# Kernel optimization log

Measured on AMD Instinct MI355X. Metric: run time of the kernel, lower is better.

Reference implementation:

```python
import jax, jax.numpy as jnp
from jax import lax

D_MODEL = 1024
BATCH = 32
SEQ = 2048
DEPTH = 4

MEM_LEN = 256
POOL_WIDTH = D_MODEL // 4
POOL_GROUPS = 4
POOL_WINDOWS = (2, 4, 8, 16)
HEAD_DIM = 64
ATTN_WIDTH = 3 * D_MODEL // 8
ATTN_HEADS = ATTN_WIDTH // HEAD_DIM
DILATED_PATTERNS = ((128, 1), (512, 4), (2048, 16))
ATTN_BLOCK = 128
LRU_WIDTH = 3 * D_MODEL // 8
LRU_BLOCKS = 6
LRU_CONV = 4
LRU_C = 8.0
MIX_WIDTH = POOL_WIDTH + ATTN_WIDTH + LRU_WIDTH
IN_WIDTH = POOL_WIDTH + 3 * ATTN_WIDTH + 2 * LRU_WIDTH
MEM_HEADS = 4
MEM_HEAD_DIM = D_MODEL // MEM_HEADS
D_FF = 2816
FFN_CONV = 3
EPS = 1e-6


def rmsnorm(x, g):
    xf = x.astype(jnp.float32)
    xf = xf * lax.rsqrt(jnp.mean(xf * xf, axis=-1, keepdims=True) + EPS)
    return (xf * g.astype(jnp.float32)).astype(x.dtype)


def causal_dwconv(x, w, b):
    K = w.shape[0]
    S = x.shape[1]
    xp = jnp.pad(x, ((0, 0), (K - 1, 0), (0, 0)))
    out = b
    for k in range(K):
        out = out + w[k] * xp[:, K - 1 - k:K - 1 - k + S]
    return out


def alibi_slopes(n):
    return jnp.asarray([2.0 ** (-8.0 * (h + 1) / n) for h in range(n)], dtype=jnp.float32)


def pool_mixer(u, pool_w, pool_scale):
    B, S, _ = u.shape
    gw = POOL_WIDTH // POOL_GROUPS
    uf = u.astype(jnp.float32)
    csum = jnp.cumsum(uf, axis=1)
    cp = jnp.concatenate([jnp.zeros_like(csum[:, :1]), csum], axis=1)
    outs = []
    for g, w in enumerate(POOL_WINDOWS):
        sl = slice(g * gw, (g + 1) * gw)
        end = cp[:, 1:, sl]
        start = jnp.concatenate([jnp.zeros((B, w - 1, gw), jnp.float32), cp[:, :S - w + 1, sl]], axis=1)
        count = jnp.minimum(jnp.arange(1, S + 1), w).astype(jnp.float32)[None, :, None]
        outs.append((end - start) / count - uf[:, :, sl])
    pooled = jnp.stack(outs, axis=2)
    mixed = jnp.einsum('bsgc,gcd->bsgd', pooled, pool_w.astype(jnp.float32)).reshape(B, S, POOL_WIDTH)
    return (mixed * pool_scale.astype(jnp.float32)).astype(u.dtype)


def sliding_window_attn(q, k, v, slopes_step, window):
    N, L, H, hd = q.shape
    Q = ATTN_BLOCK
    nb = -(-L // Q)
    Lp = nb * Q
    pad = ((0, 0), (0, Lp - L), (0, 0), (0, 0))
    q, k, v = jnp.pad(q, pad), jnp.pad(k, pad), jnp.pad(v, pad)
    qb = q.reshape(N, nb, Q, H, hd)

    def with_prev(t):
        cur = t.reshape(N, nb, Q, H, hd)
        prev = jnp.concatenate([jnp.zeros_like(cur[:, :1]), cur[:, :-1]], axis=1)
        return jnp.concatenate([prev, cur], axis=2)

    kb, vb = with_prev(k), with_prev(v)
    s = jnp.einsum('nbqhd,nbkhd->nbhqk', qb, kb) * (hd ** -0.5)
    dist = Q + jnp.arange(Q)[:, None] - jnp.arange(2 * Q)[None, :]
    key_pos = jnp.arange(nb)[:, None] * Q - Q + jnp.arange(2 * Q)[None, :]
    valid = ((dist >= 0) & (dist <= window))[None, :, :] & (key_pos >= 0)[:, None, :]
    s = s - slopes_step[:, None, None] * dist.astype(jnp.float32)
    s = jnp.where(valid[None, :, None], s, -jnp.inf)
    m = jnp.max(s, axis=-1, keepdims=True)
    p = jnp.exp(s - m)
    den = jnp.sum(p, axis=-1, keepdims=True)
    o = jnp.einsum('nbhqk,nbkhd->nbqhd', p, vb) / jnp.transpose(den, (0, 1, 3, 2, 4))
    lse = jnp.transpose((m + jnp.log(den))[..., 0], (0, 1, 3, 2))
    return o.reshape(N, Lp, H, hd)[:, :L], lse.reshape(N, Lp, H)[:, :L]


def dilated_attention(q, k, v, slopes):
    B, S, H, hd = q.shape
    outs, lses = [], []
    for window, d in DILATED_PATTERNS:
        L = S // d

        def to_sub(t):
            return t.reshape(B, L, d, H, hd).transpose(0, 2, 1, 3, 4).reshape(B * d, L, H, hd)

        o, lse = sliding_window_attn(to_sub(q), to_sub(k), to_sub(v), slopes * d, window // d)
        outs.append(o.reshape(B, d, L, H, hd).transpose(0, 2, 1, 3, 4).reshape(B, S, H, hd))
        lses.append(lse.reshape(B, d, L, H).transpose(0, 2, 1, 3).reshape(B, S, H))
    wts = jax.nn.softmax(jnp.stack(lses, axis=0), axis=0)
    return jnp.sum(wts[..., None] * jnp.stack(outs, axis=0), axis=0)


def rg_lru(x, w_a, b_a, w_x, b_x, lam):
    B, S, C = x.shape
    xb = x.reshape(B, S, LRU_BLOCKS, C // LRU_BLOCKS)
    r = jax.nn.sigmoid(jnp.einsum('bsgc,gcd->bsgd', xb, w_a.astype(jnp.float32)).reshape(B, S, C) + b_a.astype(jnp.float32))
    i = jax.nn.sigmoid(jnp.einsum('bsgc,gcd->bsgd', xb, w_x.astype(jnp.float32)).reshape(B, S, C) + b_x.astype(jnp.float32))
    log_a = -LRU_C * r * jax.nn.softplus(-lam.astype(jnp.float32))
    a = jnp.exp(log_a)
    bterm = jnp.sqrt(-jnp.expm1(2.0 * log_a)) * (i * x)

    def combine(c1, c2):
        a1, b1 = c1
        a2, b2 = c2
        return a1 * a2, a2 * b1 + b2

    _, h = lax.associative_scan(combine, (a, bterm), axis=1)
    return h


def mixer_block(h, w_in, pool_w, pool_scale, q_gain, k_gain, lru_conv_w, lru_conv_b,
                lru_wa, lru_ba, lru_wx, lru_bx, lru_lambda, w_out, slopes):
    B, S, _ = h.shape
    P, A, R = POOL_WIDTH, ATTN_WIDTH, LRU_WIDTH
    proj = jnp.einsum('bsd,de->bse', h, w_in)
    u_pool, q, k, v, x_lru, y_lru = jnp.split(proj, [P, P + A, P + 2 * A, P + 3 * A, P + 3 * A + R], axis=-1)
    out_pool = pool_mixer(u_pool, pool_w, pool_scale)
    qh = rmsnorm(q.reshape(B, S, ATTN_HEADS, HEAD_DIM), q_gain).astype(jnp.float32)
    kh = rmsnorm(k.reshape(B, S, ATTN_HEADS, HEAD_DIM), k_gain).astype(jnp.float32)
    vh = v.reshape(B, S, ATTN_HEADS, HEAD_DIM).astype(jnp.float32)
    out_attn = dilated_attention(qh, kh, vh, slopes).reshape(B, S, A).astype(h.dtype)
    xc = causal_dwconv(x_lru, lru_conv_w, lru_conv_b).astype(jnp.float32)
    hr = rg_lru(xc, lru_wa, lru_ba, lru_wx, lru_bx, lru_lambda)
    out_lru = (hr * jax.nn.gelu(y_lru.astype(jnp.float32))).astype(h.dtype)
    mixed = jnp.concatenate([out_pool, out_attn, out_lru], axis=-1)
    return jnp.einsum('bse,ed->bsd', mixed, w_out)


def memory_attn(h, mem_n, w_q, w_kv, qg, kg, w_o):
    B, S, _ = h.shape
    M = mem_n.shape[1]
    q = rmsnorm(jnp.einsum('bsd,de->bse', h, w_q).reshape(B, S, MEM_HEADS, MEM_HEAD_DIM), qg)
    k, v = jnp.split(jnp.einsum('bmd,de->bme', mem_n, w_kv), 2, axis=-1)
    k = rmsnorm(k.reshape(B, M, MEM_HEADS, MEM_HEAD_DIM), kg)
    v = v.reshape(B, M, MEM_HEADS, MEM_HEAD_DIM)
    s = jnp.einsum('bshd,bmhd->bhsm', q.astype(jnp.float32), k.astype(jnp.float32)) * (MEM_HEAD_DIM ** -0.5)
    p = jax.nn.softmax(s, axis=-1)
    o = jnp.einsum('bhsm,bmhd->bshd', p, v.astype(jnp.float32)).reshape(B, S, D_MODEL).astype(h.dtype)
    return jnp.einsum('bse,ed->bsd', o, w_o)


def conv_ffn(h, w_up, conv_w, conv_b, w_down):
    g, u = jnp.split(jnp.einsum('bsd,df->bsf', h, w_up), 2, axis=-1)
    g = causal_dwconv(g, conv_w, conv_b)
    return jnp.einsum('bsf,fd->bsd', jax.nn.gelu(g) * u, w_down)


def setup_inputs(seed: int = 0) -> dict:
    key = jax.random.key(seed)
    ks = jax.random.split(key, 32)
    L = DEPTH
    gw = POOL_WIDTH // POOL_GROUPS
    bw = LRU_WIDTH // LRU_BLOCKS

    def nrm(k, shape, scale):
        return jax.random.normal(k, shape, jnp.float32) * scale

    a0 = jax.random.uniform(ks[14], (L, LRU_WIDTH), jnp.float32, 0.9, 0.999)
    return {
        'x': nrm(ks[0], (BATCH, SEQ, D_MODEL), 1.0),
        'mem': nrm(ks[1], (BATCH, MEM_LEN, D_MODEL), 1.0),
        'norm_mix': 1.0 + nrm(ks[2], (L, D_MODEL), 0.1),
        'w_in': nrm(ks[3], (L, D_MODEL, IN_WIDTH), D_MODEL ** -0.5),
        'pool_w': nrm(ks[4], (L, POOL_GROUPS, gw, gw), gw ** -0.5),
        'pool_scale': 1.0 + nrm(ks[5], (L, POOL_WIDTH), 0.1),
        'q_gain': 1.0 + nrm(ks[6], (L, HEAD_DIM), 0.1),
        'k_gain': 1.0 + nrm(ks[7], (L, HEAD_DIM), 0.1),
        'lru_conv_w': nrm(ks[8], (L, LRU_CONV, LRU_WIDTH), LRU_CONV ** -0.5),
        'lru_conv_b': nrm(ks[9], (L, LRU_WIDTH), 0.02),
        'lru_wa': nrm(ks[10], (L, LRU_BLOCKS, bw, bw), bw ** -0.5),
        'lru_ba': nrm(ks[11], (L, LRU_WIDTH), 0.02),
        'lru_wx': nrm(ks[12], (L, LRU_BLOCKS, bw, bw), bw ** -0.5),
        'lru_bx': nrm(ks[13], (L, LRU_WIDTH), 0.02),
        'lru_lambda': jnp.log(a0) - jnp.log1p(-a0),
        'w_out': nrm(ks[15], (L, MIX_WIDTH, D_MODEL), MIX_WIDTH ** -0.5),
        'norm_mem': 1.0 + nrm(ks[16], (L, D_MODEL), 0.1),
        'norm_memkv': 1.0 + nrm(ks[17], (L, D_MODEL), 0.1),
        'w_q_mem': nrm(ks[18], (L, D_MODEL, D_MODEL), D_MODEL ** -0.5),
        'w_kv_mem': nrm(ks[19], (L, D_MODEL, 2 * D_MODEL), D_MODEL ** -0.5),
        'mq_gain': 1.0 + nrm(ks[20], (L, MEM_HEAD_DIM), 0.1),
        'mk_gain': 1.0 + nrm(ks[21], (L, MEM_HEAD_DIM), 0.1),
        'w_o_mem': nrm(ks[22], (L, D_MODEL, D_MODEL), D_MODEL ** -0.5),
        'norm_ffn': 1.0 + nrm(ks[23], (L, D_MODEL), 0.1),
        'w_up': nrm(ks[24], (L, D_MODEL, 2 * D_FF), D_MODEL ** -0.5),
        'ffn_conv_w': nrm(ks[25], (L, FFN_CONV, D_FF), FFN_CONV ** -0.5),
        'ffn_conv_b': nrm(ks[26], (L, D_FF), 0.02),
        'w_down': nrm(ks[27], (L, D_FF, D_MODEL), D_FF ** -0.5),
    }


def reference(x, mem, norm_mix, w_in, pool_w, pool_scale, q_gain, k_gain, lru_conv_w, lru_conv_b,
              lru_wa, lru_ba, lru_wx, lru_bx, lru_lambda, w_out, norm_mem, norm_memkv, w_q_mem,
              w_kv_mem, mq_gain, mk_gain, w_o_mem, norm_ffn, w_up, ffn_conv_w, ffn_conv_b, w_down):
    slopes = alibi_slopes(ATTN_HEADS)
    h = x
    for l in range(DEPTH):
        h = h + mixer_block(rmsnorm(h, norm_mix[l]), w_in[l], pool_w[l], pool_scale[l], q_gain[l], k_gain[l],
                            lru_conv_w[l], lru_conv_b[l], lru_wa[l], lru_ba[l], lru_wx[l], lru_bx[l],
                            lru_lambda[l], w_out[l], slopes)
        h = h + memory_attn(rmsnorm(h, norm_mem[l]), rmsnorm(mem, norm_memkv[l]), w_q_mem[l], w_kv_mem[l],
                            mq_gain[l], mk_gain[l], w_o_mem[l])
        h = h + conv_ffn(rmsnorm(h, norm_ffn[l]), w_up[l], ffn_conv_w[l], ffn_conv_b[l], w_down[l])
    return h
```

## Files before the change

### kernel.hip

```cpp
#include <hip/hip_runtime.h>
#include <hip/hip_cooperative_groups.h>
#include <cstdio>
#include <cstdint>
namespace cg = cooperative_groups;
namespace pg8 {
#define PG8_LAS __attribute__((address_space(3)))
typedef unsigned short bf16_t;
typedef short bf16x8 __attribute__((ext_vector_type(8)));
typedef float f32x4 __attribute__((ext_vector_type(4)));
typedef unsigned u32x4 __attribute__((ext_vector_type(4)));
constexpr int BM = 256, BK = 64, HALF = 128, HTB = HALF * BK * 2  , STAGE_BYTES = 8 * HTB, NXCD = 8, WGM = 8;

__host__ __device__ __forceinline__ int lds_byte(int r, int c) { const int st = (r >> 4) * 2 + (c >> 5), rr = r & 15, cc = c & 31, ob = rr * 64 + cc * 2; return st * 1024 + (ob ^ (((ob >> 9) & 1) << 5)); }
__host__ __device__ __forceinline__ void stage_rc(int b, int& R, int& C) { const int st = b / 1024, sb = b % 1024, swz = sb ^ (((sb >> 9) & 1) << 5); R = (st >> 1) * 16 + swz / 64; C = (st & 1) * 32 + (swz % 64) / 2; }
__host__ __device__ __forceinline__ int perm32(int rho) { const int n = rho >> 4, i = rho & 15; return 8 * (i >> 2) + 4 * n + (i & 3); }

struct Unit { int pm, pn; };
struct Gemm { const bf16_t* A; const bf16_t* Bt; int M, N, K; };

struct StaticOrder {
    int nM, nN, nwg, G, c;
    __host__ __device__ void init(int M, int N, int G_, int c_) { nM = M / BM; nN = N / BM; nwg = nM * nN; G = G_; c = c_; }
    __host__ __device__ bool next(int i, Unit& u) const {
        const long L = (long)i * G + c; if (L >= nwg) return false;
        int wgid = (int)L; { const int q = nwg / NXCD, r = nwg % NXCD, xcd = wgid % NXCD, off = wgid / NXCD; wgid = (xcd < r ? xcd * (q + 1) : r * (q + 1) + (xcd - r) * q) + off; }
        const int nig = WGM * nN, gid = wgid / nig, fm = gid * WGM, gsz = (nM - fm) < WGM ? (nM - fm) : WGM;
        u.pm = fm + ((wgid % nig) % gsz); u.pn = (wgid % nig) / gsz; return true;
    }
    __device__ __forceinline__ void a_ready(const Unit&) const {}
    __device__ __forceinline__ void done(const Unit&) const {}
};

__device__ __forceinline__ unsigned cvt_pk_bf16(float lo, float hi) { unsigned r; asm volatile("v_cvt_pk_bf16_f32 %0, %1, %2" : "=v"(r) : "v"(lo), "v"(hi)); return r; }
typedef float f32x2 __attribute__((ext_vector_type(2)));
template <class Epi, class Sched, bool ALIGN_EPI = false, bool SP2 = false>
__device__ __forceinline__ void gemm_phase(int tid_in, PG8_LAS unsigned char* lds, const Gemm g, const Sched& S, const Epi& E) {
    int tid_ = tid_in; asm volatile("" : "+v"(tid_));
    const int tid = tid_, wid = __builtin_amdgcn_readfirstlane(tid >> 6), lane = tid & 63, wr = wid >> 2, wc = wid & 3, fr = lane & 15, fq = lane >> 4;
    const int K = g.K, nt = K / BK;
    unsigned voffA[2], voffB[2];
#pragma unroll
    for (int i = 0; i < 2; ++i) { int R, C; stage_rc(tid * 16 + i * 8192, R, C); const int Rb = Epi::PERM ? ((R & ~31) + perm32(R & 31)) : R;
        voffA[i] = (unsigned)(R * K + C) * 2u; voffB[i] = (unsigned)(Rb * K + C) * 2u; }
    const size_t kstep = (size_t)(BK * 2);
    const size_t hstep = (size_t)HALF * K * 2;
    const size_t tstep = 2 * hstep;
    const unsigned ldsw = (unsigned)wid * 1024u;
    const int aoff = lds_byte(wr * 64 + fr, fq * 8), boff = lds_byte(wc * 32 + fr, fq * 8);
#define PG8_SA(b, h) (((b) * 2 + (h)) * HTB)
#define PG8_SB(b, h) ((4 + (b) * 2 + (h)) * HTB)
#define PG8_STAGE(bufoff, gbase, voff) do { _Pragma("unroll") for (int _i = 0; _i < 2; ++_i) \
        __builtin_amdgcn_global_load_lds((const unsigned*)((const char*)(gbase) + (voff)[_i]), (PG8_LAS unsigned*)(lds + (bufoff) + ldsw + _i * 8192), 16, 0, 0); } while (0)
#define PG8_LDA(dst, b, h) do { _Pragma("unroll") for (int m = 0; m < 4; ++m) _Pragma("unroll") for (int k = 0; k < 2; ++k) dst[m][k] = *(const PG8_LAS bf16x8*)(lds + PG8_SA(b, h) + aoff + m * 2048 + k * 1024); } while (0)
#define PG8_LDB(dst, b, h) do { _Pragma("unroll") for (int n = 0; n < 2; ++n) _Pragma("unroll") for (int k = 0; k < 2; ++k) dst[n][k] = *(const PG8_LAS bf16x8*)(lds + PG8_SB(b, h) + boff + n * 2048 + k * 1024); } while (0)
#define PG8_MMA(ai, bj, At, Bt) do { __builtin_amdgcn_s_setprio(1); _Pragma("unroll") for (int m = 0; m < 4; ++m) _Pragma("unroll") for (int n = 0; n < 2; ++n) _Pragma("unroll") for (int k = 0; k < 2; ++k) \
        acc[ai][bj][m][n] = __builtin_amdgcn_mfma_f32_16x16x32_bf16(Bt[n][k], At[m][k], acc[ai][bj][m][n], 0, 0, 0); __builtin_amdgcn_s_setprio(0); } while (0)
#define PG8_WAIT_V(n) asm volatile("s_waitcnt vmcnt(" #n ")" ::: "memory")
#define PG8_WAIT_L(n) asm volatile("s_waitcnt lgkmcnt(" #n ")" ::: "memory")
#define PG8_BAR __builtin_amdgcn_s_barrier()
#define PG8_SCHED __builtin_amdgcn_sched_barrier(0)
    Unit cur, nxt; int ui = 0;
    if (!S.next(0, cur)) return;
    f32x4 acc[2][2][4][2];
#pragma unroll
    for (int a = 0; a < 2; ++a)
#pragma unroll
        for (int b = 0; b < 2; ++b)
#pragma unroll
            for (int m = 0; m < 4; ++m)
#pragma unroll
                for (int n = 0; n < 2; ++n) acc[a][b][m][n] = (f32x4){0.f, 0.f, 0.f, 0.f};
    bf16x8 At[4][2], B0[2][2], B1[2][2];
    const char* cA = (const char*)g.A + (size_t)cur.pm * tstep; const char* cB = (const char*)g.Bt + (size_t)cur.pn * tstep;
    S.a_ready(cur);
    if constexpr (SP2) {
        PG8_STAGE(PG8_SB(0, 0), cB, voffB); PG8_STAGE(PG8_SB(0, 1), cB + hstep, voffB); PG8_STAGE(PG8_SA(0, 0), cA, voffA); PG8_STAGE(PG8_SA(0, 1), cA + hstep, voffA);
        if (wr == 1) PG8_BAR;
        PG8_WAIT_V(2); PG8_BAR;
        PG8_STAGE(PG8_SB(1, 0), cB + kstep, voffB); PG8_STAGE(PG8_SA(1, 0), cA + kstep, voffA); PG8_STAGE(PG8_SB(1, 1), cB + hstep + kstep, voffB);
        PG8_WAIT_V(6); PG8_BAR;
    } else {
        PG8_STAGE(PG8_SB(0, 0), cB, voffB); PG8_STAGE(PG8_SA(0, 0), cA, voffA); PG8_STAGE(PG8_SB(0, 1), cB + hstep, voffB); PG8_STAGE(PG8_SA(0, 1), cA + hstep, voffA);
        if (wr == 1) PG8_BAR;
        PG8_WAIT_V(4); PG8_BAR;
        PG8_STAGE(PG8_SB(1, 0), cB + kstep, voffB); PG8_STAGE(PG8_SA(1, 0), cA + kstep, voffA); PG8_STAGE(PG8_SB(1, 1), cB + hstep + kstep, voffB);
        PG8_WAIT_V(6); PG8_BAR;
    }
    for (;;) {
        const bool has_next = S.next(ui + 1, nxt);
        const char* nA = has_next ? (const char*)g.A + (size_t)nxt.pm * tstep : cA; const char* nB = has_next ? (const char*)g.Bt + (size_t)nxt.pn * tstep : cB;
        for (int t = 0; t < nt; t += 2) {
            const bool last = (t == nt - 2);
            const char* a1 = cA + (size_t)(t + 1) * kstep;
            const char* a2 = last ? nA : cA + (size_t)(t + 2) * kstep; const char* b2 = last ? nB : cB + (size_t)(t + 2) * kstep;
            const char* a3 = a2 + kstep; const char* b3 = b2 + kstep;
            if (last && has_next) S.a_ready(nxt);
            if constexpr (SP2) {
            PG8_LDB(B0, 0, 0); PG8_LDB(B1, 0, 1); PG8_SCHED; PG8_LDA(At, 0, 0); PG8_STAGE(PG8_SA(1, 1), a1 + hstep, voffA);
            PG8_WAIT_V(8); PG8_WAIT_L(0); PG8_BAR; PG8_MMA(0, 0, At, B0); PG8_MMA(0, 1, At, B1); PG8_BAR; PG8_SCHED;
            PG8_LDA(At, 0, 1); PG8_STAGE(PG8_SB(0, 0), b2, voffB); PG8_STAGE(PG8_SB(0, 1), b2 + hstep, voffB); PG8_STAGE(PG8_SA(0, 0), a2, voffA);
            PG8_WAIT_V(8); PG8_WAIT_L(0); PG8_BAR; PG8_MMA(1, 0, At, B0); PG8_MMA(1, 1, At, B1); PG8_BAR; PG8_SCHED;
            PG8_LDB(B0, 1, 0); PG8_LDB(B1, 1, 1); PG8_SCHED; PG8_LDA(At, 1, 0); PG8_STAGE(PG8_SA(0, 1), a2 + hstep, voffA);
            PG8_WAIT_V(8); PG8_WAIT_L(0); PG8_BAR; PG8_MMA(0, 0, At, B0); PG8_MMA(0, 1, At, B1); PG8_BAR; PG8_SCHED;
            PG8_LDA(At, 1, 1); PG8_STAGE(PG8_SB(1, 0), b3, voffB); PG8_STAGE(PG8_SB(1, 1), b3 + hstep, voffB); PG8_STAGE(PG8_SA(1, 0), a3, voffA);
            PG8_WAIT_V(8); PG8_WAIT_L(0); PG8_BAR; PG8_MMA(1, 0, At, B0); PG8_MMA(1, 1, At, B1); PG8_BAR; PG8_SCHED;
            } else {
            PG8_LDB(B0, 0, 0); PG8_SCHED; PG8_LDA(At, 0, 0); PG8_STAGE(PG8_SA(1, 1), a1 + hstep, voffA);
            PG8_WAIT_L(8); PG8_BAR; PG8_WAIT_L(0); PG8_MMA(0, 0, At, B0); PG8_BAR; PG8_SCHED;
            PG8_LDB(B1, 0, 1); PG8_STAGE(PG8_SB(0, 0), b2, voffB);
            PG8_BAR; PG8_WAIT_L(0); PG8_MMA(0, 1, At, B1); PG8_BAR;
            PG8_LDA(At, 0, 1); PG8_STAGE(PG8_SA(0, 0), a2, voffA);
            PG8_BAR; PG8_WAIT_L(0); PG8_MMA(1, 0, At, B0); PG8_BAR; PG8_SCHED;
            PG8_STAGE(PG8_SB(0, 1), b2 + hstep, voffB);
            PG8_WAIT_V(6); PG8_BAR; PG8_MMA(1, 1, At, B1); PG8_BAR;
            PG8_LDB(B0, 1, 0); PG8_SCHED; PG8_LDA(At, 1, 0); PG8_STAGE(PG8_SA(0, 1), a2 + hstep, voffA);
            PG8_WAIT_L(8); PG8_BAR; PG8_WAIT_L(0); PG8_MMA(0, 0, At, B0); PG8_BAR; PG8_SCHED;
            PG8_LDB(B1, 1, 1); PG8_STAGE(PG8_SB(1, 0), b3, voffB);
            PG8_BAR; PG8_WAIT_L(0); PG8_MMA(0, 1, At, B1); PG8_BAR;
            PG8_LDA(At, 1, 1); PG8_STAGE(PG8_SA(1, 0), a3, voffA);
            PG8_BAR; PG8_WAIT_L(0); PG8_MMA(1, 0, At, B0); PG8_BAR; PG8_SCHED;
            PG8_STAGE(PG8_SB(1, 1), b3 + hstep, voffB);
            PG8_WAIT_V(6); PG8_BAR; PG8_MMA(1, 1, At, B1); PG8_BAR;
            }
        }
        if constexpr (ALIGN_EPI) { if (wr == 0) PG8_BAR; }
        if constexpr (!Epi::AFTER_DRAIN) { E(acc, cur, wr, wc, fr, fq); S.done(cur); }
        if (!has_next) break;
#pragma unroll
        for (int a = 0; a < 2; ++a)
#pragma unroll
            for (int b = 0; b < 2; ++b)
#pragma unroll
                for (int m = 0; m < 4; ++m)
#pragma unroll
                    for (int n = 0; n < 2; ++n) acc[a][b][m][n] = (f32x4){0.f, 0.f, 0.f, 0.f};
        cur = nxt; cA = nA; cB = nB; ++ui;
        if constexpr (ALIGN_EPI) { if (wr == 1) PG8_BAR; }
    }
// ... 30 lines not shown
constexpr float LOG2E = 1.4426950408889634f;
constexpr int LDS_BYTES = 155648;
constexpr int LDS_UNIT_OFF = 155648 - 64;
constexpr int LDS_TBL_OFF = 155648 - 512;

constexpr size_t MiB = 1u << 20;
constexpr size_t WS_CTL = 0;
constexpr size_t WS_ST = 1 * MiB;
constexpr size_t WS_STM = 5 * MiB;
constexpr size_t WS_CS = 5 * MiB + 512 * 1024;
constexpr size_t WS_KST = 6 * MiB;
constexpr size_t WS_QST = 14 * MiB;
constexpr size_t WS_MEMB = 22 * MiB;
constexpr size_t WS_W = 38 * MiB;
constexpr size_t W_LAYER = 27 * MiB;
constexpr size_t W_IN = 0, W_OUT = (size_t)(4.5 * MiB), W_Q = (size_t)(6.5 * MiB), W_O = (size_t)(8.5 * MiB), W_UP = (size_t)(10.5 * MiB), W_DOWN = (size_t)(21.5 * MiB);
constexpr size_t WS_WKV = WS_W + 4 * W_LAYER;
constexpr size_t WS_HB = 162 * MiB;
constexpr size_t WS_KV = 290 * MiB;
constexpr size_t WS_BIG = 418 * MiB;
constexpr size_t WS_PROJ = WS_BIG;
constexpr size_t WS_MIXED = WS_BIG + 288 * MiB;
constexpr size_t WS_QM = WS_MIXED + 128 * MiB;
constexpr size_t WS_GU = WS_BIG;
constexpr size_t WS_ACT = WS_BIG + 352 * MiB;
constexpr size_t WS_END = WS_QM + 128 * MiB;
static_assert(WS_WKV + 16 * MiB <= WS_HB, "ws map");
static_assert(WS_ACT + 176 * MiB <= WS_END, "ws map");

struct Args { const float* in[28]; float* out; unsigned char* ws; };
struct Ctx { LAS const unsigned long long* tbl; float* out; unsigned char* ws; int wv; };
__device__ __forceinline__ const float* inptr(const Ctx& c, int i) {
    const unsigned long long v = c.tbl[i];
    const unsigned lo = __builtin_amdgcn_readfirstlane((unsigned)v), hi = __builtin_amdgcn_readfirstlane((unsigned)(v >> 32));
    return (const float*)(((unsigned long long)hi << 32) | lo);
}

__device__ __forceinline__ float bf2f(unsigned short b) { return __uint_as_float(((unsigned)b) << 16); }
__device__ __forceinline__ float bflo(unsigned w) { return __uint_as_float(w << 16); }
__device__ __forceinline__ float bfhi(unsigned w) { return __uint_as_float(w & 0xffff0000u); }
__device__ __forceinline__ unsigned pkbf(float lo, float hi) { unsigned r; asm("v_cvt_pk_bf16_f32 %0, %1, %2" : "=v"(r) : "v"(lo), "v"(hi)); return r; }
__device__ __forceinline__ unsigned short f2bf(float f) { return (unsigned short)(pkbf(f, 0.f) & 0xffffu); }
__device__ __forceinline__ float shx(float v, int lane, int m) { return __int_as_float(__builtin_amdgcn_ds_bpermute((lane ^ m) << 2, __float_as_int(v))); }
__device__ __forceinline__ float shi(float v, int src) { return __int_as_float(__builtin_amdgcn_ds_bpermute(src << 2, __float_as_int(v))); }
__device__ __forceinline__ float wave_sum(float v, int lane) {
#pragma unroll
    for (int o = 1; o < 64; o <<= 1) v += shx(v, lane, o);
    return v;
}
__device__ __forceinline__ float sigmoidf_(float x) { return __builtin_amdgcn_rcpf(1.0f + __builtin_amdgcn_exp2f(-LOG2E * x)); }
__device__ __forceinline__ float gelu_tanh(float x) {
// ... 80 lines not shown
        for (int ai = 0; ai < 2; ++ai)
#pragma unroll
            for (int m = 0; m < 4; ++m) {
                const int r = u.pm * 256 + ai * 128 + wr * 64 + m * 16 + fr;
                float ss = 0.f;
#pragma unroll
                for (int bj = 0; bj < 2; ++bj)
#pragma unroll
                    for (int n = 0; n < 2; ++n) {
                        const size_t off = (size_t)r * DM + (u.pn * 256 + bj * 128 + wc * 32 + n * 16 + 4 * fq);
                        const f32x4 v = *(const f32x4*)(resid + off) + acc[ai][bj][m][n];
                        *(f32x4*)(out + off) = v;
                        u32x2 w; w.x = pkbf(v[0], v[1]); w.y = pkbf(v[2], v[3]);
                        *(u32x2*)(hb + off) = w;
                        ss += (v[0] * v[0] + v[1] * v[1]) + (v[2] * v[2] + v[3] * v[3]);
                    }
                ss += shx(ss, fq * 16 + fr, 16); ss += shx(ss, fq * 16 + fr, 32);
                if (fq == 0) st[(size_t)r * 16 + u.pn * 4 + wc] = ss;
                asm volatile("" ::: "memory");
            }
    }
};

template <class Epi>
__device__ __forceinline__ void run_gemm(int wv, LAS unsigned char* lds, const bf16_t* A, const bf16_t* Bt, int M, int N, int K, const Epi& E) {
    pg8::Gemm g{A, Bt, M, N, K}; pg8::StaticOrder S; S.init(M, N, (int)gridDim.x, (int)blockIdx.x);
    pg8::gemm_phase<Epi, pg8::StaticOrder, true, true>(tid_w(wv), lds_l(lds), g, S, E);
}

__device__ __forceinline__ void transpose_item(const float* W, int ldw, int K, const float* gain, bf16_t* WT, int dst_row0, bool zero, LAS float* scr, int k0, int n0, int lane) {
#pragma unroll 8
    for (int i = 0; i < 32; ++i) {
        const int kk = 2 * i + (lane >> 5);
        float v = 0.f;
        if (!zero) { v = W[(size_t)(k0 + kk) * ldw + n0 + (lane & 31)]; if (gain) v *= gain[k0 + kk]; }
        scr[kk * 33 + (lane & 31)] = v;
    }
    asm volatile("s_waitcnt lgkmcnt(0)" ::: "memory");
    const int c = lane & 7;
#pragma unroll
    for (int j = 0; j < 4; ++j) {
        const int n = (lane >> 3) + 8 * j; const LAS float* s = scr + (8 * c) * 33 + n;
        u32x4 o; o.x = pkbf(s[0 * 33], s[1 * 33]); o.y = pkbf(s[2 * 33], s[3 * 33]); o.z = pkbf(s[4 * 33], s[5 * 33]); o.w = pkbf(s[6 * 33], s[7 * 33]);
        *(u32x4*)(WT + (size_t)(dst_row0 + n) * K + k0 + 8 * c) = o;
    }
    asm volatile("s_waitcnt lgkmcnt(0)" ::: "memory");
}
__device__ __forceinline__ void row_to_bf16(const float* xrow, bf16_t* orow, float* strow, int lane) {
    const f32x4* xr = (const f32x4*)xrow + lane;
    f32x4 v[4]; float s = 0.f;
// ... 9 lines not shown
    lds = lds_l(lds);
    const int tid = tid_w(a.wv), lane = tid & 63, wave = tid >> 6;
    LAS float* scr = (LAS float*)(lds + wave * 16384);
    const int gw = blockIdx.x * 8 + wave, NGW = gridDim.x * 8;
    unsigned char* ws = a.ws;
    constexpr int I_IN = 16 * 72, I_SQ = 16 * 32, I_UP = 16 * 176, I_DN = 44 * 32, I_KV = 16 * 64;
    constexpr int I_LAYER = I_IN + 3 * I_SQ + I_UP + I_DN + I_KV;
    for (int it = gw; it < DEPTH * I_LAYER; it += NGW) {
        const int l = it / I_LAYER; int r = it % I_LAYER;
        bf16_t* wl = (bf16_t*)(ws + WS_W + (size_t)l * W_LAYER);
        if (r < I_IN) {
            const int kb = r / 72, nb = r % 72, n0 = nb * 32;
            const int dst = (n0 & ~255) + 128 * ((n0 >> 5) & 1) + 32 * ((n0 >> 6) & 3);
            transpose_item(inptr(a, 3) + (size_t)l * DM * INW, INW, DM, inptr(a, 2) + l * DM, (bf16_t*)((unsigned char*)wl + W_IN), dst, n0 >= INW, scr, kb * 64, n0, lane);
            continue;
        }
        r -= I_IN;
        if (r < I_SQ) { transpose_item(inptr(a, 15) + (size_t)l * DM * DM, DM, DM, nullptr, (bf16_t*)((unsigned char*)wl + W_OUT), (r % 32) * 32, false, scr, (r / 32) * 64, (r % 32) * 32, lane); continue; }
        r -= I_SQ;
        if (r < I_SQ) { transpose_item(inptr(a, 18) + (size_t)l * DM * DM, DM, DM, inptr(a, 16) + l * DM, (bf16_t*)((unsigned char*)wl + W_Q), (r % 32) * 32, false, scr, (r / 32) * 64, (r % 32) * 32, lane); continue; }
        r -= I_SQ;
        if (r < I_SQ) { transpose_item(inptr(a, 22) + (size_t)l * DM * DM, DM, DM, nullptr, (bf16_t*)((unsigned char*)wl + W_O), (r % 32) * 32, false, scr, (r / 32) * 64, (r % 32) * 32, lane); continue; }
        r -= I_SQ;
        if (r < I_UP) { transpose_item(inptr(a, 24) + (size_t)l * DM * DFF2, DFF2, DM, inptr(a, 23) + l * DM, (bf16_t*)((unsigned char*)wl + W_UP), (r % 176) * 32, false, scr, (r / 176) * 64, (r % 176) * 32, lane); continue; }
        r -= I_UP;
        if (r < I_DN) { transpose_item(inptr(a, 27) + (size_t)l * DFF * DM, DM, DFF, nullptr, (bf16_t*)((unsigned char*)wl + W_DOWN), (r % 32) * 32, false, scr, (r / 32) * 64, (r % 32) * 32, lane); continue; }
        r -= I_DN;
        transpose_item(inptr(a, 19) + (size_t)l * DM * 2048, 2048, DM, inptr(a, 17) + l * DM, (bf16_t*)(ws + WS_WKV), l * 2048 + (r % 64) * 32, false, scr, (r / 64) * 64, (r % 64) * 32, lane);
    }
    for (int i = blockIdx.x * NTHREADS + tid; i < DEPTH * DM; i += gridDim.x * NTHREADS) { const int l = i >> 10, dd = i & 255; ((float*)(ws + WS_CS))[i] = inptr(a, 20)[l * 256 + dd] * inptr(a, 21)[l * 256 + dd] * (0.0625f * LOG2E); }
    for (int m = gw; m < MTOK; m += NGW) row_to_bf16(inptr(a, 0) + (size_t)m * DM, (bf16_t*)(ws + WS_HB) + (size_t)m * DM, (float*)(ws + WS_ST) + (size_t)m * 16, lane);
    for (int m = gw; m < MEMROWS; m += NGW) row_to_bf16(inptr(a, 1) + (size_t)m * DM, (bf16_t*)(ws + WS_MEMB) + (size_t)m * DM, (float*)(ws + WS_STM) + (size_t)m * 16, lane);
}

__device__ __forceinline__ void lru_unit(const Ctx& a, int l, int b, int g, LAS unsigned char* lds) {
    lds = lds_l(lds);
    const int tid = tid_w(a.wv), lane = tid & 63, wave = tid >> 6, l15 = lane & 15, gq = lane >> 4;
    LAS unsigned char* XT = lds;
    LAS unsigned char* XCB = lds + 19008;
    LAS float* XCF = (LAS float*)(lds + 37440);
    LAS float* AA = (LAS float*)(lds + 70208);
    LAS float* BB = (LAS float*)(lds + 102976);
    LAS unsigned char* WT = lds + 135744;
    const bf16_t* proj = (const bf16_t*)(a.ws + WS_PROJ) + (size_t)b * SEQ * NPROJ;
    bf16_t* mixed = (bf16_t*)(a.ws + WS_MIXED) + (size_t)b * SEQ * DM;
    const float* wa = inptr(a, 10) + ((size_t)l * 6 + g) * 4096; const float* wx = inptr(a, 12) + ((size_t)l * 6 + g) * 4096;
    for (int k = 0; k < 16; ++k) {
// ... 322 lines not shown
            }
            u32x4 pw; pw.x = pkbf(p[0][0], p[0][1]); pw.y = pkbf(p[0][2], p[0][3]); pw.z = pkbf(p[1][0], p[1][1]); pw.w = pkbf(p[1][2], p[1][3]);
            const bf16x8 pfrag = __builtin_bit_cast(bf16x8, pw);
#pragma unroll
            for (int dt = 0; dt < 16; ++dt) {
                const s16x4 lo = vtr(VL + (4 * gq + trq) * 544 + (16 * dt + 4 * trp) * 2);
                const s16x4 hi = vtr(VL + (16 + 4 * gq + trq) * 544 + (16 * dt + 4 * trp) * 2);
                const bf16x8 vf = (bf16x8){lo[0], lo[1], lo[2], lo[3], hi[0], hi[1], hi[2], hi[3]};
                o[dt] = __builtin_amdgcn_mfma_f32_16x16x32_bf16(pfrag, vf, o[dt], 0, 0, 0);
            }
        }
        den += shx(den, lane, 16); den += shx(den, lane, 32);
        float inv[4];
#pragma unroll
        for (int rg = 0; rg < 4; ++rg) inv[rg] = 1.0f / shi(den, 4 * gq + rg);
        const size_t orow0 = (size_t)b * SEQ + qb * 128 + wave * 16 + 4 * gq;
#pragma unroll
        for (int dt = 0; dt < 16; ++dt)
#pragma unroll
            for (int rg = 0; rg < 4; ++rg) om[(orow0 + rg) * DM + h * 256 + 16 * dt + l15] = f2bf(o[dt][rg] * inv[rg]);
    }
}

__device__ __forceinline__ void phase_act(const Ctx& a, int l) {
    const bf16_t* gu = (const bf16_t*)(a.ws + WS_GU);
    bf16_t* act = (bf16_t*)(a.ws + WS_ACT);
    const float* cw = inptr(a, 25) + (size_t)l * 3 * DFF; const float* cb = inptr(a, 26) + (size_t)l * DFF;
    const int total = MHALF * (DFF / 8);
    for (int idx = blockIdx.x * NTHREADS + tid_w(a.wv); idx < total; idx += gridDim.x * NTHREADS) {
        const int row = idx / (DFF / 8), f0 = (idx % (DFF / 8)) * 8, tl = row & (SEQ - 1);
        const bf16_t* gp = gu + (size_t)row * DFF2 + f0;
        const u32x4 g0 = *(const u32x4*)gp;
        const u32x4 g1 = (tl >= 1) ? *(const u32x4*)(gp - DFF2) : (u32x4){0u, 0u, 0u, 0u};
        const u32x4 g2 = (tl >= 2) ? *(const u32x4*)(gp - 2 * DFF2) : (u32x4){0u, 0u, 0u, 0u};
        const u32x4 uu = *(const u32x4*)(gp + DFF);
        float r[8];
#pragma unroll
        for (int j = 0; j < 4; ++j) {
            const int f = f0 + 2 * j;
            const float c0 = cb[f] + cw[f] * bflo(g0[j]) + cw[DFF + f] * bflo(g1[j]) + cw[2 * DFF + f] * bflo(g2[j]);
            const float c1 = cb[f + 1] + cw[f + 1] * bfhi(g0[j]) + cw[DFF + f + 1] * bfhi(g1[j]) + cw[2 * DFF + f + 1] * bfhi(g2[j]);
            r[2 * j] = gelu_tanh(c0) * bflo(uu[j]); r[2 * j + 1] = gelu_tanh(c1) * bfhi(uu[j]);
        }
        u32x4 w; w.x = pkbf(r[0], r[1]); w.y = pkbf(r[2], r[3]); w.z = pkbf(r[4], r[5]); w.w = pkbf(r[6], r[7]);
        *(u32x4*)(act + (size_t)row * DFF + f0) = w;
    }
}

__global__ void __launch_bounds__(NTHREADS, 2) trunk_fwd(Args ka) {
    extern __shared__ __attribute__((aligned(16))) unsigned char lds_raw[];
    LAS unsigned char* lds = (LAS unsigned char*)lds_raw;
    cg::grid_group grid = cg::this_grid();
    {
        LAS unsigned long long* tw = (LAS unsigned long long*)(lds + LDS_TBL_OFF);
        if (threadIdx.x == 0) {
#pragma unroll
            for (int i = 0; i < 28; ++i) tw[i] = (unsigned long long)ka.in[i];
        }
        __syncthreads();
    }
    Ctx a; a.tbl = (LAS const unsigned long long*)(lds + LDS_TBL_OFF); a.out = ka.out; a.ws = ka.ws; a.wv = __builtin_amdgcn_readfirstlane((int)(threadIdx.x >> 6));
    unsigned char* ws = a.ws;
    bf16_t* hb = (bf16_t*)(ws + WS_HB);
    float* st = (float*)(ws + WS_ST);

    phase_prologue(a, lds);
    grid.sync();
    {
// ... 6 lines not shown
            EpiBf<true> E{(bf16_t*)(ws + WS_PROJ), NPROJ, st, nullptr, 0, nullptr, inptr(a, 6) + l * 64, inptr(a, 7) + l * 64};
            run_gemm(a.wv, lds, hb, (const bf16_t*)(wl + W_IN), MTOK, NPROJ, DM, E);
        }
        grid.sync();
        phase_mixers(a, l, lds);
        grid.sync();
        {
            EpiRes E{l == 0 ? inptr(a, 0) : a.out, a.out, hb, st};
            run_gemm(a.wv, lds, (const bf16_t*)(ws + WS_MIXED), (const bf16_t*)(wl + W_OUT), MTOK, DM, DM, E);
        }
        grid.sync();
        {
            EpiBf<false> E{(bf16_t*)(ws + WS_QM), DM, st, (float*)(ws + WS_QST), 32, (const float*)(ws + WS_CS) + l * 1024, nullptr, nullptr};
            run_gemm(a.wv, lds, hb, (const bf16_t*)(wl + W_Q), MTOK, DM, DM, E);
        }
        grid.sync();
        phase_xattn(a, l, lds);
        grid.sync();
        {
            EpiRes E{a.out, a.out, hb, st};
            run_gemm(a.wv, lds, (const bf16_t*)(ws + WS_MIXED), (const bf16_t*)(wl + W_O), MTOK, DM, DM, E);
        }
        grid.sync();
        for (int hf = 0; hf < 2; ++hf) {
            {
                EpiBf<false> E{(bf16_t*)(ws + WS_GU), DFF2, st + (size_t)hf * MHALF * 16, nullptr, 0, nullptr, nullptr, nullptr};
                run_gemm(a.wv, lds, hb + (size_t)hf * MHALF * DM, (const bf16_t*)(wl + W_UP), MHALF, DFF2, DM, E);
            }
            grid.sync();
            phase_act(a, l);
            grid.sync();
            {
                float* oh = a.out + (size_t)hf * MHALF * DM;
                EpiRes E{oh, oh, hb + (size_t)hf * MHALF * DM, st + (size_t)hf * MHALF * 16};
                run_gemm(a.wv, lds, (const bf16_t*)(ws + WS_ACT), (const bf16_t*)(wl + W_DOWN), MHALF, DM, DFF, E);
            }
            grid.sync();
        }
    }
}

extern "C" void kernel_launch(void* const* d_in, const int* in_sizes, int n_in, void* d_out, int out_size, void* d_ws, size_t ws_size, hipStream_t stream) {
    static int grid = 0;
    if (grid == 0) {
        if (n_in != 28 || in_sizes[0] != MTOK * DM || out_size != MTOK * DM || ws_size < WS_END) {
            fprintf(stderr, "kernel_launch: unexpected shapes (n_in %d, in0 %d, out %d, ws %zu; need ws >= %zu); nothing launched\n", n_in, n_in > 0 ? in_sizes[0] : -1, out_size, ws_size, (size_t)WS_END);
            grid = -1; return;
        }
        int dev = 0, cus = 0, per_cu = 0;
        hipGetDevice(&dev);
        hipDeviceGetAttribute(&cus, hipDeviceAttributeMultiprocessorCount, dev);
        if (hipFuncSetAttribute((const void*)trunk_fwd, hipFuncAttributeMaxDynamicSharedMemorySize, LDS_BYTES) != hipSuccess) { fprintf(stderr, "kernel_launch: hipFuncSetAttribute failed\n"); grid = -1; return; }
        if (hipOccupancyMaxActiveBlocksPerMultiprocessor(&per_cu, (const void*)trunk_fwd, NTHREADS, LDS_BYTES) != hipSuccess || per_cu < 1) { fprintf(stderr, "kernel_launch: occupancy query says %d blocks per CU\n", per_cu); per_cu = 1; }
        (void)hipGetLastError();
        grid = cus;
    }
    if (grid < 0) return;
    (void)hipMemsetAsync((char*)d_ws + WS_CTL, 0, 4096, stream);
    Args a{};
    for (int i = 0; i < 28; ++i) a.in[i] = (const float*)d_in[i];
    a.out = (float*)d_out; a.ws = (unsigned char*)d_ws;
// ... 5 lines not shown
```

Before: 15.27 ms.

## Fuse FFN conv-GeLU gating into up-projection epilogue with permuted token tiles

The up-projection GEMM now loads A rows in a permuted token order so that each lane holds 8 consecutive tokens. Its epilogue applies the width-3 causal depthwise conv, GeLU and the up-branch product directly and writes bf16 activations, so the full gate/up intermediate is never stored. The W_up columns are interleaved so each 256-wide N tile holds matching gate and up halves. Tile-boundary tokens are saved to small f32 side buffers and recomputed in a lighter fix-up pass, and the two-half FFN loop becomes a single full-M pass with fewer grid syncs. The cost is extra register pressure and more complex index maps in the epilogue, plus less coalesced A loads.

```diff
diff --git a/kernel.hip b/kernel.hip
--- a/kernel.hip
+++ b/kernel.hip
@@ -33,7 +33,7 @@
 
 __device__ __forceinline__ unsigned cvt_pk_bf16(float lo, float hi) { unsigned r; asm volatile("v_cvt_pk_bf16_f32 %0, %1, %2" : "=v"(r) : "v"(lo), "v"(hi)); return r; }
 typedef float f32x2 __attribute__((ext_vector_type(2)));
-template <class Epi, class Sched, bool ALIGN_EPI = false, bool SP2 = false>
+template <class Epi, class Sched, bool ALIGN_EPI = false, bool SP2 = false, bool APERM = false>
 __device__ __forceinline__ void gemm_phase(int tid_in, PG8_LAS unsigned char* lds, const Gemm g, const Sched& S, const Epi& E) {
     int tid_ = tid_in; asm volatile("" : "+v"(tid_));
     const int tid = tid_, wid = __builtin_amdgcn_readfirstlane(tid >> 6), lane = tid & 63, wr = wid >> 2, wc = wid & 3, fr = lane & 15, fq = lane >> 4;
@@ -41,10 +41,12 @@
     unsigned voffA[2], voffB[2];
 #pragma unroll
     for (int i = 0; i < 2; ++i) { int R, C; stage_rc(tid * 16 + i * 8192, R, C); const int Rb = Epi::PERM ? ((R & ~31) + perm32(R & 31)) : R;
-        voffA[i] = (unsigned)(R * K + C) * 2u; voffB[i] = (unsigned)(Rb * K + C) * 2u; }
+        const int Ra = APERM ? ((16 * (R >> 6) + (R & 15)) * 8 + ((R >> 4) & 3)) : R;
+        voffA[i] = (unsigned)(Ra * K + C) * 2u; voffB[i] = (unsigned)(Rb * K + C) * 2u; }
     const size_t kstep = (size_t)(BK * 2);
     const size_t hstep = (size_t)HALF * K * 2;
     const size_t tstep = 2 * hstep;
+    const size_t hstepA = APERM ? (size_t)4 * K * 2 : hstep;
     const unsigned ldsw = (unsigned)wid * 1024u;
     const int aoff = lds_byte(wr * 64 + fr, fq * 8), boff = lds_byte(wc * 32 + fr, fq * 8);
 #define PG8_SA(b, h) (((b) * 2 + (h)) * HTB)
@@ -74,13 +76,13 @@
     const char* cA = (const char*)g.A + (size_t)cur.pm * tstep; const char* cB = (const char*)g.Bt + (size_t)cur.pn * tstep;
     S.a_ready(cur);
     if constexpr (SP2) {
-        PG8_STAGE(PG8_SB(0, 0), cB, voffB); PG8_STAGE(PG8_SB(0, 1), cB + hstep, voffB); PG8_STAGE(PG8_SA(0, 0), cA, voffA); PG8_STAGE(PG8_SA(0, 1), cA + hstep, voffA);
+        PG8_STAGE(PG8_SB(0, 0), cB, voffB); PG8_STAGE(PG8_SB(0, 1), cB + hstep, voffB); PG8_STAGE(PG8_SA(0, 0), cA, voffA); PG8_STAGE(PG8_SA(0, 1), cA + hstepA, voffA);
         if (wr == 1) PG8_BAR;
         PG8_WAIT_V(2); PG8_BAR;
         PG8_STAGE(PG8_SB(1, 0), cB + kstep, voffB); PG8_STAGE(PG8_SA(1, 0), cA + kstep, voffA); PG8_STAGE(PG8_SB(1, 1), cB + hstep + kstep, voffB);
         PG8_WAIT_V(6); PG8_BAR;
     } else {
-        PG8_STAGE(PG8_SB(0, 0), cB, voffB); PG8_STAGE(PG8_SA(0, 0), cA, voffA); PG8_STAGE(PG8_SB(0, 1), cB + hstep, voffB); PG8_STAGE(PG8_SA(0, 1), cA + hstep, voffA);
+        PG8_STAGE(PG8_SB(0, 0), cB, voffB); PG8_STAGE(PG8_SA(0, 0), cA, voffA); PG8_STAGE(PG8_SB(0, 1), cB + hstep, voffB); PG8_STAGE(PG8_SA(0, 1), cA + hstepA, voffA);
         if (wr == 1) PG8_BAR;
         PG8_WAIT_V(4); PG8_BAR;
         PG8_STAGE(PG8_SB(1, 0), cB + kstep, voffB); PG8_STAGE(PG8_SA(1, 0), cA + kstep, voffA); PG8_STAGE(PG8_SB(1, 1), cB + hstep + kstep, voffB);
@@ -96,16 +98,16 @@
             const char* a3 = a2 + kstep; const char* b3 = b2 + kstep;
             if (last && has_next) S.a_ready(nxt);
             if constexpr (SP2) {
-            PG8_LDB(B0, 0, 0); PG8_LDB(B1, 0, 1); PG8_SCHED; PG8_LDA(At, 0, 0); PG8_STAGE(PG8_SA(1, 1), a1 + hstep, voffA);
+            PG8_LDB(B0, 0, 0); PG8_LDB(B1, 0, 1); PG8_SCHED; PG8_LDA(At, 0, 0); PG8_STAGE(PG8_SA(1, 1), a1 + hstepA, voffA);
             PG8_WAIT_V(8); PG8_WAIT_L(0); PG8_BAR; PG8_MMA(0, 0, At, B0); PG8_MMA(0, 1, At, B1); PG8_BAR; PG8_SCHED;
             PG8_LDA(At, 0, 1); PG8_STAGE(PG8_SB(0, 0), b2, voffB); PG8_STAGE(PG8_SB(0, 1), b2 + hstep, voffB); PG8_STAGE(PG8_SA(0, 0), a2, voffA);
             PG8_WAIT_V(8); PG8_WAIT_L(0); PG8_BAR; PG8_MMA(1, 0, At, B0); PG8_MMA(1, 1, At, B1); PG8_BAR; PG8_SCHED;
-            PG8_LDB(B0, 1, 0); PG8_LDB(B1, 1, 1); PG8_SCHED; PG8_LDA(At, 1, 0); PG8_STAGE(PG8_SA(0, 1), a2 + hstep, voffA);
+            PG8_LDB(B0, 1, 0); PG8_LDB(B1, 1, 1); PG8_SCHED; PG8_LDA(At, 1, 0); PG8_STAGE(PG8_SA(0, 1), a2 + hstepA, voffA);
             PG8_WAIT_V(8); PG8_WAIT_L(0); PG8_BAR; PG8_MMA(0, 0, At, B0); PG8_MMA(0, 1, At, B1); PG8_BAR; PG8_SCHED;
             PG8_LDA(At, 1, 1); PG8_STAGE(PG8_SB(1, 0), b3, voffB); PG8_STAGE(PG8_SB(1, 1), b3 + hstep, voffB); PG8_STAGE(PG8_SA(1, 0), a3, voffA);
             PG8_WAIT_V(8); PG8_WAIT_L(0); PG8_BAR; PG8_MMA(1, 0, At, B0); PG8_MMA(1, 1, At, B1); PG8_BAR; PG8_SCHED;
             } else {
-            PG8_LDB(B0, 0, 0); PG8_SCHED; PG8_LDA(At, 0, 0); PG8_STAGE(PG8_SA(1, 1), a1 + hstep, voffA);
+            PG8_LDB(B0, 0, 0); PG8_SCHED; PG8_LDA(At, 0, 0); PG8_STAGE(PG8_SA(1, 1), a1 + hstepA, voffA);
             PG8_WAIT_L(8); PG8_BAR; PG8_WAIT_L(0); PG8_MMA(0, 0, At, B0); PG8_BAR; PG8_SCHED;
             PG8_LDB(B1, 0, 1); PG8_STAGE(PG8_SB(0, 0), b2, voffB);
             PG8_BAR; PG8_WAIT_L(0); PG8_MMA(0, 1, At, B1); PG8_BAR;
@@ -113,7 +115,7 @@
             PG8_BAR; PG8_WAIT_L(0); PG8_MMA(1, 0, At, B0); PG8_BAR; PG8_SCHED;
             PG8_STAGE(PG8_SB(0, 1), b2 + hstep, voffB);
             PG8_WAIT_V(6); PG8_BAR; PG8_MMA(1, 1, At, B1); PG8_BAR;
-            PG8_LDB(B0, 1, 0); PG8_SCHED; PG8_LDA(At, 1, 0); PG8_STAGE(PG8_SA(0, 1), a2 + hstep, voffA);
+            PG8_LDB(B0, 1, 0); PG8_SCHED; PG8_LDA(At, 1, 0); PG8_STAGE(PG8_SA(0, 1), a2 + hstepA, voffA);
             PG8_WAIT_L(8); PG8_BAR; PG8_WAIT_L(0); PG8_MMA(0, 0, At, B0); PG8_BAR; PG8_SCHED;
             PG8_LDB(B1, 1, 1); PG8_STAGE(PG8_SB(1, 0), b3, voffB);
             PG8_BAR; PG8_WAIT_L(0); PG8_MMA(0, 1, At, B1); PG8_BAR;
@@ -190,11 +192,12 @@
 constexpr size_t WS_PROJ = WS_BIG;
 constexpr size_t WS_MIXED = WS_BIG + 288 * MiB;
 constexpr size_t WS_QM = WS_MIXED + 128 * MiB;
-constexpr size_t WS_GU = WS_BIG;
-constexpr size_t WS_ACT = WS_BIG + 352 * MiB;
+constexpr size_t WS_ACT = WS_BIG;
+constexpr size_t WS_SG = WS_BIG + 352 * MiB;
+constexpr size_t WS_SU = WS_BIG + 376 * MiB;
 constexpr size_t WS_END = WS_QM + 128 * MiB;
 static_assert(WS_WKV + 16 * MiB <= WS_HB, "ws map");
-static_assert(WS_ACT + 176 * MiB <= WS_END, "ws map");
+static_assert(WS_SU + 12 * MiB <= WS_END, "ws map");
 
 struct Args { const float* in[28]; float* out; unsigned char* ws; };
 struct Ctx { LAS const unsigned long long* tbl; float* out; unsigned char* ws; int wv; };
@@ -321,10 +324,73 @@
     }
 };
 
+
+struct EpiAct {
+    static constexpr bool PERM = true, AFTER_DRAIN = false;
+    bf16_t* act; const float* st; const float* cw; const float* cb; float* sg; float* su;
+    __device__ __forceinline__ void operator()(const f32x4 (&acc)[2][2][4][2], const pg8::Unit& u, int wr, int wc, int fr, int fq) const {
+        const int lane = fq * 16 + fr;
+        const int tok0 = u.pm * 256 + (16 * wr + fr) * 8;
+        const int f0 = u.pn * 128 + 32 * wc + 8 * fq;
+        float rloc[2], rs[8];
+#pragma unroll
+        for (int k = 0; k < 2; ++k) {
+            const f32x4* sp = (const f32x4*)(st + (size_t)(tok0 + 2 * fq + k) * 16);
+            const f32x4 s0 = sp[0], s1 = sp[1], s2 = sp[2], s3 = sp[3];
+            const float ssum = ((s0[0] + s0[1]) + (s0[2] + s0[3])) + ((s1[0] + s1[1]) + (s1[2] + s1[3])) + ((s2[0] + s2[1]) + (s2[2] + s2[3])) + ((s3[0] + s3[1]) + (s3[2] + s3[3]));
+            rloc[k] = rsqrtf(ssum * (1.0f / 1024.0f) + EPSF);
+        }
+#pragma unroll
+        for (int e = 0; e < 8; ++e) rs[e] = shi(rloc[e & 1], (e >> 1) * 16 + fr);
+        float* sgp = sg + ((size_t)u.pm * 8 + wr * 4) * DFF + f0;
+        float* sup = su + ((size_t)u.pm * 4 + wr * 2) * DFF + f0;
+#pragma unroll
+        for (int n = 0; n < 2; ++n) {
+            unsigned res[8][2];
+#pragma unroll
+            for (int ip = 0; ip < 2; ++ip) {
+                float av[2][8];
+#pragma unroll
+                for (int ic = 0; ic < 2; ++ic) {
+                    const int i = 2 * ip + ic, c = 4 * n + i;
+                    float g[8], uu[8];
+#pragma unroll
+                    for (int e = 0; e < 8; ++e) { g[e] = acc[e >> 2][0][e & 3][n][i] * rs[e]; uu[e] = acc[e >> 2][1][e & 3][n][i] * rs[e]; }
+                    const float p1 = shi(g[7], lane - 1), p2 = shi(g[6], lane - 1);
+                    const float w0 = cw[f0 + c], w1 = cw[DFF + f0 + c], w2 = cw[2 * DFF + f0 + c], bb = cb[f0 + c];
+#pragma unroll
+                    for (int e = 0; e < 8; ++e) {
+                        const float gm1 = (e >= 1) ? g[e >= 1 ? e - 1 : 0] : p1;
+                        const float gm2 = (e >= 2) ? g[e >= 2 ? e - 2 : 0] : (e == 1 ? p1 : p2);
+                        av[ic][e] = gelu_tanh(bb + w0 * g[e] + w1 * gm1 + w2 * gm2) * uu[e];
+                    }
+                    if (fr == 0) { sgp[c] = g[0]; sgp[DFF + c] = g[1]; sup[c] = uu[0]; sup[DFF + c] = uu[1]; }
+                    if (fr == 15) { sgp[2 * DFF + c] = g[6]; sgp[3 * DFF + c] = g[7]; }
+                }
+#pragma unroll
+                for (int e = 0; e < 8; ++e) res[e][ip] = pkbf(av[0][e], av[1][e]);
+                asm volatile("" ::: "memory");
+            }
+#pragma unroll
+            for (int e = 0; e < 8; ++e) {
+                if (fr == 0 && e < 2) continue;
+                u32x2 w; w.x = res[e][0]; w.y = res[e][1];
+                *(u32x2*)(act + (size_t)(tok0 + e) * DFF + f0 + 4 * n) = w;
+            }
+            asm volatile("" ::: "memory");
+        }
+    }
+};
+
 template <class Epi>
 __device__ __forceinline__ void run_gemm(int wv, LAS unsigned char* lds, const bf16_t* A, const bf16_t* Bt, int M, int N, int K, const Epi& E) {
     pg8::Gemm g{A, Bt, M, N, K}; pg8::StaticOrder S; S.init(M, N, (int)gridDim.x, (int)blockIdx.x);
     pg8::gemm_phase<Epi, pg8::StaticOrder, true, true>(tid_w(wv), lds_l(lds), g, S, E);
+}
+template <class Epi>
+__device__ __forceinline__ void run_gemm_aperm(int wv, LAS unsigned char* lds, const bf16_t* A, const bf16_t* Bt, int M, int N, int K, const Epi& E) {
+    pg8::Gemm g{A, Bt, M, N, K}; pg8::StaticOrder S; S.init(M, N, (int)gridDim.x, (int)blockIdx.x);
+    pg8::gemm_phase<Epi, pg8::StaticOrder, true, true, true>(tid_w(wv), lds_l(lds), g, S, E);
 }
 
 __device__ __forceinline__ void transpose_item(const float* W, int ldw, int K, const float* gain, bf16_t* WT, int dst_row0, bool zero, LAS float* scr, int k0, int n0, int lane) {
@@ -380,7 +446,7 @@
         r -= I_SQ;
         if (r < I_SQ) { transpose_item(inptr(a, 22) + (size_t)l * DM * DM, DM, DM, nullptr, (bf16_t*)((unsigned char*)wl + W_O), (r % 32) * 32, false, scr, (r / 32) * 64, (r % 32) * 32, lane); continue; }
         r -= I_SQ;
-        if (r < I_UP) { transpose_item(inptr(a, 24) + (size_t)l * DM * DFF2, DFF2, DM, inptr(a, 23) + l * DM, (bf16_t*)((unsigned char*)wl + W_UP), (r % 176) * 32, false, scr, (r / 176) * 64, (r % 176) * 32, lane); continue; }
+        if (r < I_UP) { transpose_item(inptr(a, 24) + (size_t)l * DM * DFF2, DFF2, DM, inptr(a, 23) + l * DM, (bf16_t*)((unsigned char*)wl + W_UP), ((((r % 176) * 32) % DFF) / 128) * 256 + 128 * (((r % 176) * 32) / DFF) + (((r % 176) * 32) % DFF) % 128, false, scr, (r / 176) * 64, (r % 176) * 32, lane); continue; }
         r -= I_UP;
         if (r < I_DN) { transpose_item(inptr(a, 27) + (size_t)l * DFF * DM, DM, DFF, nullptr, (bf16_t*)((unsigned char*)wl + W_DOWN), (r % 32) * 32, false, scr, (r / 32) * 64, (r % 32) * 32, lane); continue; }
         r -= I_DN;
@@ -749,28 +815,29 @@
     }
 }
 
-__device__ __forceinline__ void phase_act(const Ctx& a, int l) {
-    const bf16_t* gu = (const bf16_t*)(a.ws + WS_GU);
+__device__ __forceinline__ void phase_ffn_fix(const Ctx& a, int l) {
+    const float* sg = (const float*)(a.ws + WS_SG); const float* su = (const float*)(a.ws + WS_SU);
     bf16_t* act = (bf16_t*)(a.ws + WS_ACT);
     const float* cw = inptr(a, 25) + (size_t)l * 3 * DFF; const float* cb = inptr(a, 26) + (size_t)l * DFF;
-    const int total = MHALF * (DFF / 8);
+    const int total = 256 * 4 * (DFF / 4);
     for (int idx = blockIdx.x * NTHREADS + tid_w(a.wv); idx < total; idx += gridDim.x * NTHREADS) {
-        const int row = idx / (DFF / 8), f0 = (idx % (DFF / 8)) * 8, tl = row & (SEQ - 1);
-        const bf16_t* gp = gu + (size_t)row * DFF2 + f0;
-        const u32x4 g0 = *(const u32x4*)gp;
-        const u32x4 g1 = (tl >= 1) ? *(const u32x4*)(gp - DFF2) : (u32x4){0u, 0u, 0u, 0u};
-        const u32x4 g2 = (tl >= 2) ? *(const u32x4*)(gp - 2 * DFF2) : (u32x4){0u, 0u, 0u, 0u};
-        const u32x4 uu = *(const u32x4*)(gp + DFF);
-        float r[8];
-#pragma unroll
-        for (int j = 0; j < 4; ++j) {
-            const int f = f0 + 2 * j;
-            const float c0 = cb[f] + cw[f] * bflo(g0[j]) + cw[DFF + f] * bflo(g1[j]) + cw[2 * DFF + f] * bflo(g2[j]);
-            const float c1 = cb[f + 1] + cw[f + 1] * bfhi(g0[j]) + cw[DFF + f + 1] * bfhi(g1[j]) + cw[2 * DFF + f + 1] * bfhi(g2[j]);
-            r[2 * j] = gelu_tanh(c0) * bflo(uu[j]); r[2 * j + 1] = gelu_tanh(c1) * bfhi(uu[j]);
-        }
-        u32x4 w; w.x = pkbf(r[0], r[1]); w.y = pkbf(r[2], r[3]); w.z = pkbf(r[4], r[5]); w.w = pkbf(r[6], r[7]);
-        *(u32x4*)(act + (size_t)row * DFF + f0) = w;
+        const int f = (idx % (DFF / 4)) * 4, j = (idx / (DFF / 4)) & 3, pm = idx / (DFF / 4) / 4, wr = j >> 1, e = j & 1;
+        const float* sgt = sg + (size_t)pm * 8 * DFF + f;
+        const f32x4 z = (f32x4){0.f, 0.f, 0.f, 0.f};
+        const bool hasprev = (pm & 7) != 0;
+        const f32x4 prev7 = hasprev ? *(const f32x4*)(sgt - (size_t)8 * DFF + 7 * DFF) : z;
+        const f32x4 prev6 = hasprev ? *(const f32x4*)(sgt - (size_t)8 * DFF + 6 * DFF) : z;
+        const f32x4 gc = *(const f32x4*)(sgt + (size_t)(wr * 4 + e) * DFF);
+        f32x4 gm1, gm2;
+        if (e == 1) { gm1 = *(const f32x4*)(sgt + (size_t)(wr * 4) * DFF); gm2 = wr ? *(const f32x4*)(sgt + (size_t)3 * DFF) : prev7; }
+        else { gm1 = wr ? *(const f32x4*)(sgt + (size_t)3 * DFF) : prev7; gm2 = wr ? *(const f32x4*)(sgt + (size_t)2 * DFF) : prev6; }
+        const f32x4 uu = *(const f32x4*)(su + ((size_t)pm * 4 + wr * 2 + e) * DFF + f);
+        const f32x4 w0 = *(const f32x4*)(cw + f), w1 = *(const f32x4*)(cw + DFF + f), w2 = *(const f32x4*)(cw + 2 * DFF + f), bb = *(const f32x4*)(cb + f);
+        float r[4];
+#pragma unroll
+        for (int i = 0; i < 4; ++i) r[i] = gelu_tanh(bb[i] + w0[i] * gc[i] + w1[i] * gm1[i] + w2[i] * gm2[i]) * uu[i];
+        u32x2 w; w.x = pkbf(r[0], r[1]); w.y = pkbf(r[2], r[3]);
+        *(u32x2*)(act + (size_t)(pm * 256 + wr * 128 + e) * DFF + f) = w;
     }
 }
 
@@ -823,21 +890,18 @@
             run_gemm(a.wv, lds, (const bf16_t*)(ws + WS_MIXED), (const bf16_t*)(wl + W_O), MTOK, DM, DM, E);
         }
         grid.sync();
-        for (int hf = 0; hf < 2; ++hf) {
-            {
-                EpiBf<false> E{(bf16_t*)(ws + WS_GU), DFF2, st + (size_t)hf * MHALF * 16, nullptr, 0, nullptr, nullptr, nullptr};
-                run_gemm(a.wv, lds, hb + (size_t)hf * MHALF * DM, (const bf16_t*)(wl + W_UP), MHALF, DFF2, DM, E);
-            }
-            grid.sync();
-            phase_act(a, l);
-            grid.sync();
-            {
-                float* oh = a.out + (size_t)hf * MHALF * DM;
-                EpiRes E{oh, oh, hb + (size_t)hf * MHALF * DM, st + (size_t)hf * MHALF * 16};
-                run_gemm(a.wv, lds, (const bf16_t*)(ws + WS_ACT), (const bf16_t*)(wl + W_DOWN), MHALF, DM, DFF, E);
-            }
-            grid.sync();
-        }
+        {
+            EpiAct E{(bf16_t*)(ws + WS_ACT), st, inptr(a, 25) + (size_t)l * 3 * DFF, inptr(a, 26) + (size_t)l * DFF, (float*)(ws + WS_SG), (float*)(ws + WS_SU)};
+            run_gemm_aperm(a.wv, lds, hb, (const bf16_t*)(wl + W_UP), MTOK, DFF2, DM, E);
+        }
+        grid.sync();
+        phase_ffn_fix(a, l);
+        grid.sync();
+        {
+            EpiRes E{a.out, a.out, hb, st};
+            run_gemm(a.wv, lds, (const bf16_t*)(ws + WS_ACT), (const bf16_t*)(wl + W_DOWN), MTOK, DM, DFF, E);
+        }
+        grid.sync();
     }
 }
 
```

After: 13.32 ms. 12.7% less time.
